# Kernel tuning notes

Hardware: AMD Instinct MI355X
Metric: run time of the kernel (lower is better)

## Reference

```python
import jax, jax.numpy as jnp
from jax import lax
import numpy as np

D_MODEL = 1024
BATCH = 4
SEQ = 8192
DEPTH = 2

N_BRANCH = 3
BRANCH_DIM = D_MODEL
CONV_DIM = BRANCH_DIM
CONV_WIDTH = 3
MLSTM_HEADS = 8
MLSTM_DV = BRANCH_DIM // MLSTM_HEADS
MLSTM_DK = MLSTM_DV // 2
MLSTM_CHUNK = 128
GATE_CAP = 15.0
MLA_NOPE = 128
MLA_ROPE = 64
MLA_V = 128
MLA_HEADS = BRANCH_DIM // MLA_V
Q_LORA = D_MODEL // 4
KV_LORA = D_MODEL // 8
ROPE_BASE = 10000.0
ATTN_BLOCK = 128
D_FF = 4 * D_MODEL
NORM_EPS = 1e-6

IN_SPLITS = (
    CONV_DIM, CONV_DIM, CONV_DIM,
    MLSTM_HEADS * MLSTM_DK, MLSTM_HEADS * MLSTM_DK,
    MLSTM_HEADS * MLSTM_DV, MLSTM_HEADS * MLSTM_DV,
    MLSTM_HEADS, MLSTM_HEADS,
    Q_LORA, KV_LORA, MLA_ROPE,
    N_BRANCH * D_MODEL,
)
IN_DIM = (3 * CONV_DIM + 2 * MLSTM_HEADS * MLSTM_DK + 2 * MLSTM_HEADS * MLSTM_DV + 2 * MLSTM_HEADS
          + Q_LORA + KV_LORA + MLA_ROPE + N_BRANCH * D_MODEL)


def rms_norm(x, g):
    xf = x.astype(jnp.float32)
    y = xf * lax.rsqrt(jnp.mean(xf * xf, axis=-1, keepdims=True) + NORM_EPS)
    return (y * g.astype(jnp.float32)).astype(x.dtype)


def rope_tables(positions):
    inv_freq = ROPE_BASE ** (-jnp.arange(0, MLA_ROPE, 2, dtype=jnp.float32) / MLA_ROPE)
    ang = positions.astype(jnp.float32)[..., None] * inv_freq
    return jnp.cos(ang), jnp.sin(ang)


def apply_rope(x, cos, sin):
    half = MLA_ROPE // 2
    xf = x.astype(jnp.float32)
    x1, x2 = xf[..., :half], xf[..., half:]
    out = jnp.concatenate([x1 * cos - x2 * sin, x1 * sin + x2 * cos], axis=-1)
    return out.astype(x.dtype)


def split_columns(proj):
    idx = np.cumsum(np.array(IN_SPLITS))[:-1].tolist()
    return jnp.split(proj, idx, axis=-1)


def soft_cap(z):
    return GATE_CAP * jnp.tanh(z / GATE_CAP)


def short_conv_mixer(gate_b, gate_c, u, conv_w):
    z = gate_c * u
    zc = lax.conv_general_dilated(
        z, conv_w[:, None, :].astype(z.dtype), window_strides=(1,),
        padding=[(CONV_WIDTH - 1, 0)],
        dimension_numbers=('NWC', 'WIO', 'NWC'),
        feature_group_count=CONV_DIM)
    return gate_b * zc


def mlstm_mixer(q, k, v, o_pre, i_pre, f_pre, b_i, b_f, head_norm):
    bsz, seq = q.shape[:2]
    nc, L = seq // MLSTM_CHUNK, MLSTM_CHUNK
    f32 = jnp.float32

    def heads(t, d):
        return t.astype(f32).reshape(bsz, nc, L, MLSTM_HEADS, d).transpose(0, 3, 1, 2, 4)

    qh = heads(q, MLSTM_DK) * (MLSTM_DK ** -0.5)
    kh = heads(k, MLSTM_DK)
    vh = heads(v, MLSTM_DV)
    log_i = soft_cap(i_pre.astype(f32) + b_i.astype(f32))
    log_f = jax.nn.log_sigmoid(soft_cap(f_pre.astype(f32) + b_f.astype(f32)))
    log_i = log_i.reshape(bsz, nc, L, MLSTM_HEADS).transpose(0, 3, 1, 2)
    log_f = log_f.reshape(bsz, nc, L, MLSTM_HEADS).transpose(0, 3, 1, 2)

    b = jnp.cumsum(log_f, axis=-1)
    b_last = b[..., -1]
    a = b_last[..., None] - b + log_i
    m_loc = jnp.max(a, axis=-1)
    w = jnp.exp(a - m_loc[..., None])
    c_loc = jnp.einsum('bhcs,bhcsk,bhcsv->bhckv', w, kh, vh)
    n_loc = jnp.einsum('bhcs,bhcsk->bhck', w, kh)

    def step(carry, xs):
        c_st, n_st, m_st = carry
        bl, ml, cl, nl = xs
        m_new = jnp.maximum(bl + m_st, ml)
        s_old = jnp.exp(bl + m_st - m_new)
        s_loc = jnp.exp(ml - m_new)
        c_new = s_old[..., None, None] * c_st + s_loc[..., None, None] * cl
        n_new = s_old[..., None] * n_st + s_loc[..., None] * nl
        return (c_new, n_new, m_new), (c_st, n_st, m_st)

    init = (jnp.zeros((bsz, MLSTM_HEADS, MLSTM_DK, MLSTM_DV), f32),
            jnp.zeros((bsz, MLSTM_HEADS, MLSTM_DK), f32),
            jnp.zeros((bsz, MLSTM_HEADS), f32))
    xs = (jnp.moveaxis(b_last, 2, 0), jnp.moveaxis(m_loc, 2, 0),
          jnp.moveaxis(c_loc, 2, 0), jnp.moveaxis(n_loc, 2, 0))
    _, (c_prev, n_prev, m_prev) = lax.scan(step, init, xs)
    c_prev = jnp.moveaxis(c_prev, 0, 2)
    n_prev = jnp.moveaxis(n_prev, 0, 2)
    m_prev = jnp.moveaxis(m_prev, 0, 2)

    g = b + m_prev[..., None]
    d = b[..., :, None] - b[..., None, :] + log_i[..., None, :]
    causal = jnp.tril(jnp.ones((L, L), dtype=bool))
    d = jnp.where(causal, d, -jnp.inf)
    m_t = jnp.maximum(g, jnp.max(d, axis=-1))
    inter = jnp.exp(g - m_t)
    s = jnp.einsum('bhctk,bhcsk->bhcts', qh, kh) * jnp.exp(d - m_t[..., None])
    num = inter[..., None] * jnp.einsum('bhctk,bhckv->bhctv', qh, c_prev) + jnp.einsum('bhcts,bhcsv->bhctv', s, vh)
    den = inter * jnp.einsum('bhctk,bhck->bhct', qh, n_prev) + jnp.sum(s, axis=-1)
    h = num / jnp.maximum(jnp.abs(den), jnp.exp(-m_t))[..., None]
    h = h.transpose(0, 2, 3, 1, 4).reshape(bsz, seq, MLSTM_HEADS, MLSTM_DV)
    h = rms_norm(h, head_norm.reshape(MLSTM_HEADS, MLSTM_DV))
    h = h.reshape(bsz, seq, MLSTM_HEADS * MLSTM_DV) * jax.nn.sigmoid(o_pre.astype(f32))
    return h.astype(q.dtype)


def blocked_causal_attention(q, k, v):
    bsz, nh, seq, dh = q.shape
    nb = seq // ATTN_BLOCK
    scale = dh ** -0.5
    qb = q.reshape(bsz, nh, nb, ATTN_BLOCK, dh).transpose(2, 0, 1, 3, 4)
    key_idx = jnp.arange(seq)

    def one_block(args):
        qi, bi = args
        sc = jnp.einsum('bhqd,bhkd->bhqk', qi, k).astype(jnp.float32) * scale
        q_idx = bi * ATTN_BLOCK + jnp.arange(ATTN_BLOCK)
        sc = jnp.where(key_idx[None, :] <= q_idx[:, None], sc, -jnp.inf)
        p = jax.nn.softmax(sc, axis=-1)
        return jnp.einsum('bhqk,bhkd->bhqd', p.astype(v.dtype), v)

    out = lax.map(one_block, (qb, jnp.arange(nb)))
    return out.transpose(1, 2, 0, 3, 4).reshape(bsz, nh, seq, v.shape[-1])


def mla_mixer(c_q, c_kv, k_rope, q_a_norm, w_uq, kv_a_norm, w_ukv, q_norm, k_norm, cos, sin):
    bsz, seq = c_q.shape[:2]
    q = (rms_norm(c_q, q_a_norm) @ w_uq).reshape(bsz, seq, MLA_HEADS, MLA_NOPE + MLA_ROPE)
    kv = (rms_norm(c_kv, kv_a_norm) @ w_ukv).reshape(bsz, seq, MLA_HEADS, MLA_NOPE + MLA_V)
    q_nope = rms_norm(q[..., :MLA_NOPE], q_norm[:MLA_NOPE])
    q_pe = apply_rope(rms_norm(q[..., MLA_NOPE:], q_norm[MLA_NOPE:]), cos[:, :, None, :], sin[:, :, None, :])
    k_nope = rms_norm(kv[..., :MLA_NOPE], k_norm[:MLA_NOPE])
    v = kv[..., MLA_NOPE:]
    k_pe = apply_rope(rms_norm(k_rope, k_norm[MLA_NOPE:]), cos, sin)
    k_pe = jnp.broadcast_to(k_pe[:, :, None, :], (bsz, seq, MLA_HEADS, MLA_ROPE))
    qh = jnp.concatenate([q_nope, q_pe], axis=-1).transpose(0, 2, 1, 3)
    kh = jnp.concatenate([k_nope, k_pe], axis=-1).transpose(0, 2, 1, 3)
    vh = v.transpose(0, 2, 1, 3)
    o = blocked_causal_attention(qh, kh, vh)
    return o.transpose(0, 2, 1, 3).reshape(bsz, seq, MLA_HEADS * MLA_V)


def hybrid_layer(x, cos, sin, mix_norm, w_in, conv_w, b_i, b_f, head_norm,
                 q_a_norm, w_uq, kv_a_norm, w_ukv, q_norm, k_norm,
                 w_branch, w_out, mlp_norm, w_up, w_down):
    bsz, seq = x.shape[:2]
    xn = rms_norm(x, mix_norm)
    (cb, cc, cu, mq, mk, mv, mo, mi, mf, cq, ckv, krope, gate_pre) = split_columns(xn @ w_in)
    y_a = short_conv_mixer(cb, cc, cu, conv_w)
    y_b = mlstm_mixer(mq, mk, mv, mo, mi, mf, b_i, b_f, head_norm)
    y_c = mla_mixer(cq, ckv, krope, q_a_norm, w_uq, kv_a_norm, w_ukv, q_norm, k_norm, cos, sin)
    ys = jnp.stack([y_a, y_b, y_c], axis=0)
    branch = jnp.einsum('nbsc,ncd->nbsd', ys, w_branch)
    gates = jax.nn.sigmoid(gate_pre.reshape(bsz, seq, N_BRANCH, D_MODEL))
    merged = jnp.einsum('bsnd,nbsd->bsd', gates, branch)
    x = x + merged @ w_out
    h = rms_norm(x, mlp_norm)
    x = x + jnp.square(jax.nn.relu(h @ w_up)) @ w_down
    return x


def setup_inputs(seed: int = 0) -> dict:
    key = jax.random.key(seed)
    ks = jax.random.split(key, 24)
    f32 = jnp.float32

    def nrm(k, shape, scale):
        return jax.random.normal(k, shape, f32) * scale

    def gain(k, shape):
        return 1.0 + 0.1 * jax.random.normal(k, shape, f32)

    x = jax.random.normal(ks[0], (BATCH, SEQ, D_MODEL), f32)
    offsets = jax.random.randint(ks[1], (BATCH, 1), 0, 4096, dtype=jnp.int32)
    positions = (offsets + jnp.arange(SEQ, dtype=jnp.int32)[None, :]).astype(jnp.int32)
    f_bias = jnp.linspace(3.0, 6.0, MLSTM_HEADS, dtype=f32)[None, :] + 0.1 * jax.random.normal(ks[5], (DEPTH, MLSTM_HEADS), f32)
    return {
        'x': x,
        'positions': positions,
        'mix_norm': gain(ks[2], (DEPTH, D_MODEL)),
        'w_in': nrm(ks[3], (DEPTH, D_MODEL, IN_DIM), D_MODEL ** -0.5),
        'conv_w': nrm(ks[4], (DEPTH, CONV_WIDTH, CONV_DIM), CONV_WIDTH ** -0.5),
        'mlstm_igate_bias': nrm(ks[6], (DEPTH, MLSTM_HEADS), 0.1),
        'mlstm_fgate_bias': f_bias,
        'mlstm_head_norm': gain(ks[7], (DEPTH, MLSTM_HEADS * MLSTM_DV)),
        'mla_q_a_norm': gain(ks[8], (DEPTH, Q_LORA)),
        'mla_w_uq': nrm(ks[9], (DEPTH, Q_LORA, MLA_HEADS * (MLA_NOPE + MLA_ROPE)), Q_LORA ** -0.5),
        'mla_kv_a_norm': gain(ks[10], (DEPTH, KV_LORA)),
        'mla_w_ukv': nrm(ks[11], (DEPTH, KV_LORA, MLA_HEADS * (MLA_NOPE + MLA_V)), KV_LORA ** -0.5),
        'mla_q_norm': gain(ks[12], (DEPTH, MLA_NOPE + MLA_ROPE)),
        'mla_k_norm': gain(ks[13], (DEPTH, MLA_NOPE + MLA_ROPE)),
        'w_branch': nrm(ks[14], (DEPTH, N_BRANCH, BRANCH_DIM, D_MODEL), BRANCH_DIM ** -0.5),
        'w_out': nrm(ks[15], (DEPTH, D_MODEL, D_MODEL), D_MODEL ** -0.5),
        'mlp_norm': gain(ks[16], (DEPTH, D_MODEL)),
        'w_up': nrm(ks[17], (DEPTH, D_MODEL, D_FF), D_MODEL ** -0.5),
        'w_down': nrm(ks[18], (DEPTH, D_FF, D_MODEL), D_FF ** -0.5),
    }


def reference(x, positions, mix_norm, w_in, conv_w, mlstm_igate_bias, mlstm_fgate_bias,
              mlstm_head_norm, mla_q_a_norm, mla_w_uq, mla_kv_a_norm, mla_w_ukv,
              mla_q_norm, mla_k_norm, w_branch, w_out, mlp_norm, w_up, w_down):
    cos, sin = rope_tables(positions)
    for l in range(DEPTH):
        x = hybrid_layer(x, cos, sin, mix_norm[l], w_in[l], conv_w[l],
                         mlstm_igate_bias[l], mlstm_fgate_bias[l], mlstm_head_norm[l],
                         mla_q_a_norm[l], mla_w_uq[l], mla_kv_a_norm[l], mla_w_ukv[l],
                         mla_q_norm[l], mla_k_norm[l], w_branch[l], w_out[l],
                         mlp_norm[l], w_up[l], w_down[l])
    return x
```

## Files before the change

### kernel.hip

```cpp
#include <hip/hip_runtime.h>
#include <hip/hip_cooperative_groups.h>
#include <cstdio>
#include <cstdint>
namespace cg = cooperative_groups;

typedef unsigned short bf16_t;
typedef short bf16x8 __attribute__((ext_vector_type(8)));
typedef float f32x4 __attribute__((ext_vector_type(4)));

constexpr int TR = 8192;
constexpr int NBATCH = 4, NLAYER = 2;
constexpr int NIN = 9728;
constexpr int NIN_O = 9680;
constexpr float EPS = 1e-6f;
constexpr size_t LDS_BYTES = 73728;
constexpr size_t LDS_TOTAL = 2 * LDS_BYTES + 256;

constexpr size_t al256(size_t x) { return (x + 255) & ~(size_t)255; }
constexpr size_t SZ_WIN = (size_t)NIN * 1024 * 2, SZ_WUQ = 1536 * 256 * 2, SZ_WUKV = 2048 * 128 * 2, SZ_WBR = (size_t)3 * 1024 * 1024 * 2,
                 SZ_WOUT = 1024 * 1024 * 2, SZ_WUP = (size_t)4096 * 1024 * 2, SZ_WDN = (size_t)4096 * 1024 * 2;
constexpr size_t OFF_WIN = 0;
constexpr size_t OFF_WUQ = OFF_WIN + 2 * SZ_WIN;
constexpr size_t OFF_WUKV = OFF_WUQ + 2 * SZ_WUQ;
constexpr size_t OFF_WBR = OFF_WUKV + 2 * SZ_WUKV;
// ... 122 lines not shown
    G_STORE(p, 0);
    __syncthreads();
  }
#undef G_LOAD
#undef G_STORE
#undef G_COMPUTE
}

#define STG_DECL uint4 st_a0, st_a1, st_a2, st_a3, st_b0, st_b1, st_b2, st_b3
#define STG_ARGS st_a0, st_a1, st_a2, st_a3, st_b0, st_b1, st_b2, st_b3
#define STG_PARAMS uint4& st_a0, uint4& st_a1, uint4& st_a2, uint4& st_a3, uint4& st_b0, uint4& st_b1, uint4& st_b2, uint4& st_b3
__device__ __forceinline__ void g256_issue(STG_PARAMS, const bf16_t* __restrict__ A, int lda, const bf16_t* __restrict__ B, int ldb) {
  const int tid = otid512(), lrow = tid >> 3, lch = tid & 7;
  const bf16_t* a2 = A + (size_t)lrow * lda + lch * 8; const bf16_t* b2 = B + (size_t)lrow * ldb + lch * 8;
  const size_t sa = (size_t)64 * lda, sb = (size_t)64 * ldb;
  st_a0 = *(const uint4*)(a2); st_a1 = *(const uint4*)(a2 + sa); st_a2 = *(const uint4*)(a2 + 2 * sa); st_a3 = *(const uint4*)(a2 + 3 * sa);
  st_b0 = *(const uint4*)(b2); st_b1 = *(const uint4*)(b2 + sb); st_b2 = *(const uint4*)(b2 + 2 * sb); st_b3 = *(const uint4*)(b2 + 3 * sb);
}
__device__ __forceinline__ void gemm256(const bf16_t* __restrict__ A, int lda, const bf16_t* __restrict__ B, int ldb, int K, unsigned char* lds, f32x4 (&acc)[8][4], STG_PARAMS) {
  const int tid = otid512(), lane = tid & 63, wid = tid >> 6, wr = wid >> 2, wc = wid & 3, l15 = lane & 15, lg = lane >> 4;
  const int lrow = tid >> 3, lch = tid & 7;
#pragma unroll
  for (int mt = 0; mt < 8; ++mt)
#pragma unroll
    for (int nt = 0; nt < 4; ++nt) acc[mt][nt] = (f32x4){0.f, 0.f, 0.f, 0.f};
  const bf16_t* Ap = A + (size_t)lrow * lda + lch * 8;
  const bf16_t* Bp = B + (size_t)lrow * ldb + lch * 8;
  const size_t sa = (size_t)64 * lda, sb = (size_t)64 * ldb;
  const int so0 = swz8(lrow, lch);
  uint4 &pa0 = st_a0, &pa1 = st_a1, &pa2 = st_a2, &pa3 = st_a3, &pb0 = st_b0, &pb1 = st_b1, &pb2 = st_b2, &pb3 = st_b3;
#define H_LOAD(kt_) do { const bf16_t* a2 = Ap + (kt_) * 64; const bf16_t* b2 = Bp + (kt_) * 64; \
    pa0 = *(const uint4*)(a2); pa1 = *(const uint4*)(a2 + sa); pa2 = *(const uint4*)(a2 + 2 * sa); pa3 = *(const uint4*)(a2 + 3 * sa); \
    pb0 = *(const uint4*)(b2); pb1 = *(const uint4*)(b2 + sb); pb2 = *(const uint4*)(b2 + 2 * sb); pb3 = *(const uint4*)(b2 + 3 * sb); } while (0)
#define H_STORE(buf_) do { unsigned char* d_ = lds + (buf_) * 65536 + so0; \
    *(uint4*)(d_) = pa0; *(uint4*)(d_ + 8192) = pa1; *(uint4*)(d_ + 16384) = pa2; *(uint4*)(d_ + 24576) = pa3; \
    *(uint4*)(d_ + 32768) = pb0; *(uint4*)(d_ + 40960) = pb1; *(uint4*)(d_ + 49152) = pb2; *(uint4*)(d_ + 57344) = pb3; } while (0)
  const int nk = K >> 6;
  H_STORE(0);
  H_LOAD(1);
  __syncthreads();
  for (int kt = 0; kt < nk; ++kt) {
    const unsigned char* cur = lds + (kt & 1) * 65536;
    unsigned char* nx_ = lds + ((kt + 1) & 1) * 65536 + so0;
    const int k2 = kt + 2 < nk ? kt + 2 : kt;
    const bf16_t* a2 = Ap + k2 * 64; const bf16_t* b2 = Bp + k2 * 64;
#define RS_A(r, i) do { *(uint4*)(nx_ + (i) * 8192) = r; r = *(const uint4*)(a2 + (i) * sa); } while (0)
#define RS_B(r, i) do { *(uint4*)(nx_ + 32768 + (i) * 8192) = r; r = *(const uint4*)(b2 + (i) * sb); } while (0)
    {
      const unsigned char* ab = cur + swz8(wr * 128 + l15, lg);
      const unsigned char* bb = cur + 32768 + swz8(wc * 64 + l15, lg);
      const int kx = (swz8(l15, 4 + lg) - swz8(l15, lg));
      bf16x8 b0[4], b1[4], aA[4], aB[4];
#define LDB(dst, off) _Pragma("unroll") for (int nt = 0; nt < 4; ++nt) dst[nt] = *(const bf16x8*)(bb + (off) + nt * 2048)
#define LDA(dst, off, mh) _Pragma("unroll") for (int m = 0; m < 4; ++m) dst[m] = *(const bf16x8*)(ab + (off) + ((mh) * 4 + m) * 2048)
#define MMA(aX, bX, mh) _Pragma("unroll") for (int m = 0; m < 4; ++m) _Pragma("unroll") for (int nt = 0; nt < 4; ++nt) acc[(mh) * 4 + m][nt] = MFMA(bX[nt], aX[m], acc[(mh) * 4 + m][nt])
      LDB(b0, 0); LDA(aA, 0, 0);
      __builtin_amdgcn_sched_barrier(0);
      LDA(aB, 0, 1);
      RS_A(pa0, 0); RS_A(pa1, 1); RS_A(pa2, 2);
      MMA(aA, b0, 0);
      __builtin_amdgcn_sched_barrier(0);
      LDB(b1, kx); LDA(aA, kx, 0);
      RS_A(pa3, 3); RS_B(pb0, 0); RS_B(pb1, 1);
      MMA(aB, b0, 1);
      __builtin_amdgcn_sched_barrier(0);
      LDA(aB, kx, 1);
      RS_B(pb2, 2); RS_B(pb3, 3);
      MMA(aA, b1, 0);
      __builtin_amdgcn_sched_barrier(0);
      MMA(aB, b1, 1);
#undef LDB
#undef LDA
#undef MMA
    }
#undef RS_A
#undef RS_B
    __builtin_amdgcn_sched_barrier(0);
    __syncthreads();
  }
#undef H_LOAD
#undef H_STORE
}

__device__ __forceinline__ int map_in(int n) {
  if (n < 6144) return n;
  if (n < 6592) return n + 16;
  if (n < 6608) return n - 448;
  if (n < 6656) return -1;
  return n - 48;
}
__device__ __forceinline__ int map_uq(int n) { return n < 1024 ? (n >> 7) * 192 + (n & 127) : ((n - 1024) >> 6) * 192 + 128 + ((n - 1024) & 63); }
__device__ __forceinline__ int map_ukv(int n) { return n < 1024 ? (n >> 7) * 256 + (n & 127) : ((n - 1024) >> 7) * 256 + 128 + ((n - 1024) & 127); }

__device__ __forceinline__ void transpose_tile(const float* __restrict__ W, int NO, int K, bf16_t* __restrict__ out, int N, int MAP, const float* __restrict__ gain,
                               int tile, float* ldsf) {
  const int ntn = N >> 6, n0 = (tile % ntn) << 6, k0 = (tile / ntn) << 6;
  const int tl = threadIdx.x & 255;
  {
    const int r = tl >> 4, c4 = (tl & 15) * 4, n = n0 + c4;
    const int o = MAP == 0 ? n : MAP == 1 ? map_in(n) : MAP == 2 ? map_uq(n) : map_ukv(n);
#pragma unroll
    for (int i = 0; i < 4; ++i) {
      const int k = k0 + r + 16 * i;
      float4 v = o >= 0 ? *(const float4*)(W + (size_t)k * NO + o) : make_float4(0.f, 0.f, 0.f, 0.f);
      if (gain) { const float g = gain[k]; v.x *= g; v.y *= g; v.z *= g; v.w *= g; }
      *(float4*)(ldsf + (r + 16 * i) * 68 + c4) = v;
    }
  }
  __syncthreads();
  {
    const int nn = tl >> 2, kq = tl & 3;
#pragma unroll
    for (int j = 0; j < 2; ++j) {
      const int kk = (kq + 4 * j) * 8;
      uint4 o;
      o.x = pk2(ldsf[(kk + 0) * 68 + nn], ldsf[(kk + 1) * 68 + nn]); o.y = pk2(ldsf[(kk + 2) * 68 + nn], ldsf[(kk + 3) * 68 + nn]);
      o.z = pk2(ldsf[(kk + 4) * 68 + nn], ldsf[(kk + 5) * 68 + nn]); o.w = pk2(ldsf[(kk + 6) * 68 + nn], ldsf[(kk + 7) * 68 + nn]);
      *(uint4*)(out + (size_t)(n0 + nn) * K + k0 + kk) = o;
    }
  }
  __syncthreads();
}

__device__ __forceinline__ void prologue(const Params& p, unsigned char* lds) {
  const int half = ohalf();
  float* ldsf = (float*)(lds + half * LDS_BYTES);
  unsigned char* ws = ows(p.ws);
  const int G = 2 * gridDim.x, bid = 2 * blockIdx.x + half, tid = threadIdx.x & 255;
  constexpr int TL = 2432 + 96 + 64 + 768 + 256 + 1024 + 1024;
  for (int it = bid; it < 2 * TL; it += G) {
    const int l = it / TL; int r = it % TL;
    if (r < 2432) { transpose_tile(p.w_in + (size_t)l * 1024 * NIN_O, NIN_O, 1024, (bf16_t*)(ws + OFF_WIN + l * SZ_WIN), NIN, 1, p.mix_norm + l * 1024, r, ldsf); continue; }
    r -= 2432;
    if (r < 96) { transpose_tile(p.w_uq + (size_t)l * 256 * 1536, 1536, 256, (bf16_t*)(ws + OFF_WUQ + l * SZ_WUQ), 1536, 2, p.q_a_norm + l * 256, r, ldsf); continue; }
    r -= 96;
    if (r < 64) { transpose_tile(p.w_ukv + (size_t)l * 128 * 2048, 2048, 128, (bf16_t*)(ws + OFF_WUKV + l * SZ_WUKV), 2048, 3, p.kv_a_norm + l * 128, r, ldsf); continue; }
    r -= 64;
    if (r < 768) { const int br = r >> 8; transpose_tile(p.w_branch + ((size_t)l * 3 + br) * 1024 * 1024, 1024, 1024, (bf16_t*)(ws + OFF_WBR + l * SZ_WBR) + (size_t)br * 1024 * 1024, 1024, 0, nullptr, r & 255, ldsf); continue; }
    r -= 768;
    if (r < 256) { transpose_tile(p.w_out + (size_t)l * 1024 * 1024, 1024, 1024, (bf16_t*)(ws + OFF_WOUT + l * SZ_WOUT), 1024, 0, nullptr, r, ldsf); continue; }
    r -= 256;
    if (r < 1024) { transpose_tile(p.w_up + (size_t)l * 1024 * 4096, 4096, 1024, (bf16_t*)(ws + OFF_WUP + l * SZ_WUP), 4096, 0, p.mlp_norm + l * 1024, r, ldsf); continue; }
    r -= 1024;
    transpose_tile(p.w_down + (size_t)l * 4096 * 1024, 1024, 4096, (bf16_t*)(ws + OFF_WDN + l * SZ_WDN), 1024, 0, nullptr, r, ldsf);
  }
  {
    bf16_t* XB = (bf16_t*)(ws + OFF_XB); float* SSX = (float*)(ws + OFF_SSX);
    for (int it = bid; it < 16384; it += G) {
      const int t = it * 2 + (tid >> 7), c = (tid & 127) * 8;
      const float4 a = *(const float4*)(p.x + (size_t)t * 1024 + c), b = *(const float4*)(p.x + (size_t)t * 1024 + c + 4);
      uint4 o; o.x = pk2(a.x, a.y); o.y = pk2(a.z, a.w); o.z = pk2(b.x, b.y); o.w = pk2(b.z, b.w);
      *(uint4*)(XB + (size_t)t * 1024 + c) = o;
      float s = a.x * a.x + a.y * a.y + a.z * a.z + a.w * a.w + b.x * b.x + b.y * b.y + b.z * b.z + b.w * b.w;
      s += __shfl_xor(s, 1); s += __shfl_xor(s, 2); s += __shfl_xor(s, 4);
      if ((tid & 7) == 0) SSX[(size_t)t * 16 + (c >> 6)] = s;
    }
  }
  {
    float* COS = (float*)(ws + OFF_COS); float* SIN = (float*)(ws + OFF_SIN);
    for (int it = bid; it < 4096; it += G) {
      const int e = it * 256 + tid, t = e >> 5, i = e & 31;
      const float invf = (float)exp(-(double)i * (9.210340371976184 / 32.0));
      const float ang = (float)p.pos[t] * invf;
      double a = (double)ang;
      const double n = rint(a * 0.15915494309189535);
      double r = a - n * 6.283185307179586477;
// ... 550 lines not shown
#pragma unroll
        for (int mt = 0; mt < 2; ++mt)
#pragma unroll
          for (int nt = 0; nt < 4; ++nt)
#pragma unroll
            for (int jj = 0; jj < 4; ++jj)
              if (kt * 64 + nt * 16 + lg * 4 + jj > r0 + mt * 16 + l15) s[mt][nt][jj] = -INFINITY;
      }
      bf16x8 pf[2][2];
#pragma unroll
      for (int mt = 0; mt < 2; ++mt) {
        float mx = -INFINITY;
#pragma unroll
        for (int nt = 0; nt < 4; ++nt) mx = fmaxf(mx, fmaxf(fmaxf(s[mt][nt][0], s[mt][nt][1]), fmaxf(s[mt][nt][2], s[mt][nt][3])));
        mx = fmaxf(mx, __shfl_xor(mx, 16)); mx = fmaxf(mx, __shfl_xor(mx, 32));
        if (__any(mx > 8.f || mrun[mt] == -INFINITY)) {
          const float d = fmaxf(mx, 0.f);
          const float base = mrun[mt] == -INFINITY ? 0.f : mrun[mt];
          const float alpha = mrun[mt] == -INFINITY ? 0.f : __builtin_amdgcn_exp2f(-d);
          mrun[mt] = base + d;
          lsum[mt] *= alpha;
#pragma unroll
          for (int dt = 0; dt < 8; ++dt) o[mt][dt] *= alpha;
#pragma unroll
          for (int nt = 0; nt < 4; ++nt) s[mt][nt] -= d;
        }
        float rsum = 0.f;
#pragma unroll
        for (int nt = 0; nt < 4; ++nt)
#pragma unroll
          for (int jj = 0; jj < 4; ++jj) { const float pv = __builtin_amdgcn_exp2f(s[mt][nt][jj]); s[mt][nt][jj] = pv; rsum += pv; }
        lsum[mt] += rsum;
#pragma unroll
        for (int kk = 0; kk < 2; ++kk) {
          union { bf16x8 v; unsigned u[4]; } t;
          t.u[0] = pk2(s[mt][2 * kk][0], s[mt][2 * kk][1]); t.u[1] = pk2(s[mt][2 * kk][2], s[mt][2 * kk][3]);
          t.u[2] = pk2(s[mt][2 * kk + 1][0], s[mt][2 * kk + 1][1]); t.u[3] = pk2(s[mt][2 * kk + 1][2], s[mt][2 * kk + 1][3]);
          pf[mt][kk] = t.v;
        }
      }
#pragma unroll
      for (int kk = 0; kk < 2; ++kk)
#pragma unroll
        for (int dt = 0; dt < 8; ++dt) {

          union { bf16x8 v; uint2 h2[2]; } vf;
          vf.h2[0] = *(const uint2*)(lds + (kk ? vfa1 : vfa0) + dt * 2048);
          vf.h2[1] = *(const uint2*)(lds + (kk ? vfb1 : vfb0) + dt * 2048);
#pragma unroll
          for (int mt = 0; mt < 2; ++mt) o[mt][dt] = MFMA(vf.v, pf[mt][kk], o[mt][dt]);
        }
    }
  }
  __syncthreads();
  unsigned char* xr = lds0 + LDS_BYTES;
  if (half == 1) {
#pragma unroll
    for (int mt = 0; mt < 2; ++mt)
#pragma unroll
      for (int dt = 0; dt < 8; ++dt) *(f32x4*)(xr + ((mt * 8 + dt) * 256 + tid) * 16) = o[mt][dt];
    *(f32x4*)(xr + 65536 + tid * 16) = (f32x4){mrun[0], mrun[1], lsum[0], lsum[1]};
  }
  __syncthreads();
  if (half == 0) {
    const f32x4 ml = *(const f32x4*)(xr + 65536 + tid * 16);
#pragma unroll
    for (int mt = 0; mt < 2; ++mt) {
      const float m1 = ml[mt], l1 = ml[2 + mt];
      const float mn = fmaxf(mrun[mt], m1);
      const float a0 = __builtin_amdgcn_exp2f(mrun[mt] - mn), a1 = __builtin_amdgcn_exp2f(m1 - mn);
      const float inv = 1.f / red4(lsum[mt] * a0 + l1 * a1);
      const int row = r0 + mt * 16 + l15;
#pragma unroll
      for (int dt = 0; dt < 8; ++dt) {
        const f32x4 o1 = *(const f32x4*)(xr + ((mt * 8 + dt) * 256 + tid) * 16);
        o[mt][dt] = (o[mt][dt] * a0 + o1 * a1) * inv;
      }
#pragma unroll
      for (int dt = 0; dt < 8; dt += 2) st_pair(YC + (size_t)row * 1024 + h * 128 + dt * 16, o[mt][dt], o[mt][dt + 1], lg);
    }
  }
}

__device__ __forceinline__ void phase4(const Params& p, int l, unsigned char* lds0) {
  unsigned char* ws = ows(p.ws); const int half = ohalf(); unsigned char* lds = lds0 + half * LDS_BYTES;
  const bf16_t* Y = (const bf16_t*)(ws + OFF_YA); const bf16_t* WT = (const bf16_t*)(ws + OFF_WBR + l * SZ_WBR);
  const bf16_t* GATES = (const bf16_t*)(ws + OFF_GATES); bf16_t* MRG = (bf16_t*)(ws + OFF_MRG); float* MRGF = (float*)(ws + OFF_CONV);
  const int tix = otid(), lane = tix & 63, wid = tix >> 6, wr = wid >> 1, wc = wid & 1, l15 = lane & 15, lg = lane >> 4;
  for (int tile = 2 * blockIdx.x + half; tile < 64 * 8; tile += 2 * gridDim.x) {
    const int mtile = tile & 63, ntile = tile >> 6;
#pragma unroll 1
    for (int br = 0; br < 3; ++br) {
      f32x4 acc[4][4];
      gemm_core<2, 2>(Y + (size_t)br * TR * 1024 + (size_t)mtile * 128 * 1024, 1024, WT + (size_t)br * 1024 * 1024 + (size_t)ntile * 128 * 1024, 1024, 1024, lds, acc);
      const int t2 = otid(), ln2 = t2 & 63, w2 = t2 >> 6;
      const int row0 = mtile * 128 + (w2 >> 1) * 64 + (ln2 & 15), col0 = ntile * 128 + (w2 & 1) * 64 + (ln2 >> 4) * 4;
      const bf16_t* gp = GATES + (size_t)row0 * 3072 + br * 1024 + col0;
      float* fp = MRGF + (size_t)row0 * 1024 + col0;
      bf16_t* op = MRG + (size_t)row0 * 1024 + col0;
#pragma unroll
      for (int mt = 0; mt < 4; ++mt) {
#pragma unroll
        for (int nt = 0; nt < 4; ++nt) {
          const uint2 g = *(const uint2*)(gp + mt * 16 * 3072 + nt * 16);
          f32x4 v;
          v[0] = bflo(g.x) * acc[mt][nt][0]; v[1] = bfhi(g.x) * acc[mt][nt][1]; v[2] = bflo(g.y) * acc[mt][nt][2]; v[3] = bfhi(g.y) * acc[mt][nt][3];
          if (br > 0) v += *(const f32x4*)(fp + mt * 16 * 1024 + nt * 16);
          if (br < 2) *(f32x4*)(fp + mt * 16 * 1024 + nt * 16) = v; else st4bf(op + mt * 16 * 1024 + nt * 16, v[0], v[1], v[2], v[3]);
        }
        asm volatile("" ::: "memory");
      }
    }
  }
}

__device__ __forceinline__ void gemm_resid(const bf16_t* A, int K, const bf16_t* WT, const float* resid, float* R, bf16_t* XBo, float* SSo, unsigned char* lds0) {
  const int half = ohalf(); unsigned char* lds = lds0 + half * LDS_BYTES;
  const int tix = otid(), lane = tix & 63, wid = tix >> 6, wr = wid >> 1, wc = wid & 1, l15 = lane & 15, lg = lane >> 4;
  for (int tile = 2 * blockIdx.x + half; tile < 64 * 8; tile += 2 * gridDim.x) {
    const int mtile = tile & 63, ntile = tile >> 6;
    const int rbase = mtile * 128 + wr * 64, cbase = ntile * 128 + wc * 64;
    f32x4 acc[4][4];
    gemm_core<2, 2>(A + (size_t)mtile * 128 * K, K, WT + (size_t)ntile * 128 * K, K, K, lds, acc);
#pragma unroll
    for (int mt = 0; mt < 4; ++mt) {
      const int row = rbase + mt * 16 + l15;
      float s = 0.f;
#pragma unroll
      for (int nt = 0; nt < 4; ++nt) {
        const size_t off = (size_t)row * 1024 + cbase + nt * 16 + lg * 4;
        const f32x4 v = *(const f32x4*)(resid + off) + acc[mt][nt];
        *(f32x4*)(R + off) = v;
        acc[mt][nt] = v;
        if (XBo) s += v[0] * v[0] + v[1] * v[1] + v[2] * v[2] + v[3] * v[3];
      }
      if (XBo) { bf16_t* rp = XBo + (size_t)row * 1024 + cbase; st_pair(rp, acc[mt][0], acc[mt][1], lg); st_pair(rp + 32, acc[mt][2], acc[mt][3], lg); }
      if (XBo) { s = red4(s); if (lg == 0) SSo[(size_t)row * 16 + ntile * 2 + wc] = s; }
    }
  }
}

__device__ __forceinline__ void phase7(const Params& p, int l, unsigned char* lds) {
  unsigned char* ws = ows(p.ws);
  const bf16_t* XB1 = (const bf16_t*)(ws + OFF_XB1); const bf16_t* WT = (const bf16_t*)(ws + OFF_WUP + l * SZ_WUP);
  const float* SS1 = (const float*)(ws + OFF_SS1); bf16_t* H = (bf16_t*)(ws + OFF_H);
  STG_DECL;
  { const int t0 = blockIdx.x < 32 * 16 ? blockIdx.x : 0; g256_issue(STG_ARGS, XB1 + (size_t)(t0 & 31) * 256 * 1024, 1024, WT + (size_t)(t0 >> 5) * 256 * 1024, 1024); }
  for (int tile = blockIdx.x; tile < 32 * 16; tile += gridDim.x) {
    const int mtile = tile & 31, ntile = tile >> 5;
    f32x4 acc[8][4];
    gemm256(XB1 + (size_t)mtile * 256 * 1024, 1024, WT + (size_t)ntile * 256 * 1024, 1024, 1024, lds, acc, STG_ARGS);
    { const int nx = tile + (int)gridDim.x < 32 * 16 ? tile + (int)gridDim.x : tile;
      g256_issue(STG_ARGS, XB1 + (size_t)(nx & 31) * 256 * 1024, 1024, WT + (size_t)(nx >> 5) * 256 * 1024, 1024); }
    const int tix = otid512(), lane = tix & 63, wid = tix >> 6, l15 = lane & 15, lg = lane >> 4;
    const int rbase = mtile * 256 + (wid >> 2) * 128, cbase = ntile * 256 + (wid & 3) * 64;
#pragma unroll
    for (int mt = 0; mt < 8; ++mt) {
      const int row = rbase + mt * 16 + l15;
      const float4* sp = (const float4*)(SS1 + (size_t)row * 16);
      const float4 a = sp[0], b2 = sp[1], c = sp[2], d = sp[3];
      const float s = (a.x + a.y + a.z + a.w) + (b2.x + b2.y + b2.z + b2.w) + (c.x + c.y + c.z + c.w) + (d.x + d.y + d.z + d.w);
      const float r = rsqrtf(s * (1.f / 1024.f) + EPS);
#pragma unroll
      for (int nt = 0; nt < 4; ++nt) {
        f32x4 v = acc[mt][nt] * r;
#pragma unroll
        for (int jj = 0; jj < 4; ++jj) { const float t = fmaxf(v[jj], 0.f); v[jj] = t * t; }
        acc[mt][nt] = v;
      }
      { bf16_t* rp = H + (size_t)row * 4096 + cbase;
        st_pair(rp, acc[mt][0], acc[mt][1], lg); st_pair(rp + 32, acc[mt][2], acc[mt][3], lg); }
    }
  }
}

#define XB_TMO      128
#define XB_XCNT(j)  (256  + 64 * (j))
#define XB_XSUB(j)  (1280 + 64 * (j))
#define XB_XGEN(j)  (2304 + 64 * (j))
#define XB_TOP      3328
#define XB_TOPGEN   3392
#define XCD_BAR_WORDS 3456
#define XB_SPIN_CAP (1u << 18)
#define LAS __attribute__((address_space(3)))

__device__ __forceinline__ unsigned xb_ld(unsigned* p)              { return __hip_atomic_load(p, __ATOMIC_RELAXED, __HIP_MEMORY_SCOPE_AGENT); }
__device__ __forceinline__ unsigned xb_add(unsigned* p, unsigned v) { return __hip_atomic_fetch_add(p, v, __ATOMIC_RELAXED, __HIP_MEMORY_SCOPE_AGENT); }
__device__ __forceinline__ unsigned xb_xcc_id() { return (unsigned)__builtin_amdgcn_s_getreg((3 << 11) | 20) & 0xFu; }
#define XB_SPIN(cond, bar) do { unsigned _sp = 0; while (cond) { __builtin_amdgcn_s_sleep(1); \
    if ((++_sp & 255u) == 0u) { if (xb_ld(&(bar)[XB_TMO])) break; if (_sp > XB_SPIN_CAP) { atomicAdd(&(bar)[XB_TMO], 1u); break; } } } } while (0)

struct XcdBarrier {
    unsigned* bar; unsigned x;
    volatile LAS unsigned* st;
};

__device__ __forceinline__ XcdBarrier xcd_barrier_post(unsigned* bar, volatile LAS unsigned* st) {
    XcdBarrier b; b.bar = bar; b.x = xb_xcc_id(); b.st = st;
    if (threadIdx.x == 0) (void)xb_add(&bar[XB_XCNT(b.x)], 1u);
    return b;
}
__device__ __forceinline__ void xcd_barrier_complete(unsigned* bar, unsigned x, unsigned& nloc, unsigned& nx) {
    const unsigned G = gridDim.x * gridDim.y * gridDim.z;
    unsigned sum, cnt, mine, sp = 0u;
    for (;;) {
        sum = 0u; cnt = 0u; mine = 0u;
// ... 112 lines not shown
```

Baseline: 7.499 ms.

## Use 256x128 block-wide GEMM tiles for branch merge and residual projections

Adds a gemm256x128 routine in which all 512 threads of a block cooperate on a 256x128 output tile with double-buffered LDS, replacing the per-half 128x128 tiles in phase4 and gemm_resid. In phase4 the three gated branch products are also accumulated in registers, so the fp32 merge scratch buffer is no longer written and re-read between branches. This cuts global traffic and the number of B-tile loads. The cost is fewer tiles (256) to spread across the grid, which can hurt load balance, and more register pressure from the extra accumulator set.

```diff
diff --git a/kernel.hip b/kernel.hip
--- a/kernel.hip
+++ b/kernel.hip
@@ -228,6 +228,64 @@
 #undef H_STORE
 }
 
+__device__ __forceinline__ void gemm256x128(const bf16_t* __restrict__ A, int lda, const bf16_t* __restrict__ B, int ldb, int K, unsigned char* lds, f32x4 (&acc)[4][4]) {
+  const int tid = otid512(), lane = tid & 63, wid = tid >> 6, wr = wid >> 1, wc = wid & 1, l15 = lane & 15, lg = lane >> 4;
+  const int lrow = tid >> 3, lch = tid & 7;
+#pragma unroll
+  for (int mt = 0; mt < 4; ++mt)
+#pragma unroll
+    for (int nt = 0; nt < 4; ++nt) acc[mt][nt] = (f32x4){0.f, 0.f, 0.f, 0.f};
+  const bf16_t* Ap = A + (size_t)lrow * lda + lch * 8;
+  const bf16_t* Bp = B + (size_t)lrow * ldb + lch * 8;
+  const size_t sa = (size_t)64 * lda, sb = (size_t)64 * ldb;
+  const int so0 = swz8(lrow, lch);
+  uint4 pa0, pa1, pa2, pa3, pb0, pb1;
+  const int nk = K >> 6;
+  pa0 = *(const uint4*)(Ap); pa1 = *(const uint4*)(Ap + sa); pa2 = *(const uint4*)(Ap + 2 * sa); pa3 = *(const uint4*)(Ap + 3 * sa);
+  pb0 = *(const uint4*)(Bp); pb1 = *(const uint4*)(Bp + sb);
+  { unsigned char* d_ = lds + so0;
+    *(uint4*)(d_) = pa0; *(uint4*)(d_ + 8192) = pa1; *(uint4*)(d_ + 16384) = pa2; *(uint4*)(d_ + 24576) = pa3;
+    *(uint4*)(d_ + 32768) = pb0; *(uint4*)(d_ + 40960) = pb1; }
+  pa0 = *(const uint4*)(Ap + 64); pa1 = *(const uint4*)(Ap + sa + 64); pa2 = *(const uint4*)(Ap + 2 * sa + 64); pa3 = *(const uint4*)(Ap + 3 * sa + 64);
+  pb0 = *(const uint4*)(Bp + 64); pb1 = *(const uint4*)(Bp + sb + 64);
+  __syncthreads();
+  const int abo = swz8(wr * 64 + l15, lg), bbo = 32768 + swz8(wc * 64 + l15, lg);
+  const int kx = (swz8(l15, 4 + lg) - swz8(l15, lg));
+  for (int kt = 0; kt < nk; ++kt) {
+    const unsigned char* cur = lds + (kt & 1) * 49152;
+    unsigned char* nx_ = lds + ((kt + 1) & 1) * 49152 + so0;
+    const int k2 = kt + 2 < nk ? kt + 2 : kt;
+    const bf16_t* a2 = Ap + k2 * 64; const bf16_t* b2 = Bp + k2 * 64;
+    bf16x8 a0[4], b0[4], a1[4], b1[4];
+#pragma unroll
+    for (int m = 0; m < 4; ++m) a0[m] = *(const bf16x8*)(cur + abo + m * 2048);
+#pragma unroll
+    for (int n = 0; n < 4; ++n) b0[n] = *(const bf16x8*)(cur + bbo + n * 2048);
+    __builtin_amdgcn_sched_barrier(0);
+#pragma unroll
+    for (int m = 0; m < 4; ++m) a1[m] = *(const bf16x8*)(cur + abo + kx + m * 2048);
+#pragma unroll
+    for (int n = 0; n < 4; ++n) b1[n] = *(const bf16x8*)(cur + bbo + kx + n * 2048);
+    *(uint4*)(nx_) = pa0; pa0 = *(const uint4*)(a2);
+    *(uint4*)(nx_ + 8192) = pa1; pa1 = *(const uint4*)(a2 + sa);
+    *(uint4*)(nx_ + 16384) = pa2; pa2 = *(const uint4*)(a2 + 2 * sa);
+#pragma unroll
+    for (int m = 0; m < 4; ++m)
+#pragma unroll
+      for (int n = 0; n < 4; ++n) acc[m][n] = MFMA(b0[n], a0[m], acc[m][n]);
+    __builtin_amdgcn_sched_barrier(0);
+    *(uint4*)(nx_ + 24576) = pa3; pa3 = *(const uint4*)(a2 + 3 * sa);
+    *(uint4*)(nx_ + 32768) = pb0; pb0 = *(const uint4*)(b2);
+    *(uint4*)(nx_ + 40960) = pb1; pb1 = *(const uint4*)(b2 + sb);
+#pragma unroll
+    for (int m = 0; m < 4; ++m)
+#pragma unroll
+      for (int n = 0; n < 4; ++n) acc[m][n] = MFMA(b1[n], a1[m], acc[m][n]);
+    __builtin_amdgcn_sched_barrier(0);
+    __syncthreads();
+  }
+}
+
 __device__ __forceinline__ int map_in(int n) {
   if (n < 6144) return n;
   if (n < 6592) return n + 16;
@@ -944,46 +1002,49 @@
   }
 }
 
-__device__ __forceinline__ void phase4(const Params& p, int l, unsigned char* lds0) {
-  unsigned char* ws = ows(p.ws); const int half = ohalf(); unsigned char* lds = lds0 + half * LDS_BYTES;
+__device__ __forceinline__ void phase4(const Params& p, int l, unsigned char* lds) {
+  unsigned char* ws = ows(p.ws);
   const bf16_t* Y = (const bf16_t*)(ws + OFF_YA); const bf16_t* WT = (const bf16_t*)(ws + OFF_WBR + l * SZ_WBR);
-  const bf16_t* GATES = (const bf16_t*)(ws + OFF_GATES); bf16_t* MRG = (bf16_t*)(ws + OFF_MRG); float* MRGF = (float*)(ws + OFF_CONV);
-  const int tix = otid(), lane = tix & 63, wid = tix >> 6, wr = wid >> 1, wc = wid & 1, l15 = lane & 15, lg = lane >> 4;
-  for (int tile = 2 * blockIdx.x + half; tile < 64 * 8; tile += 2 * gridDim.x) {
-    const int mtile = tile & 63, ntile = tile >> 6;
+  const bf16_t* GATES = (const bf16_t*)(ws + OFF_GATES); bf16_t* MRG = (bf16_t*)(ws + OFF_MRG);
+  for (int tile = blockIdx.x; tile < 32 * 8; tile += gridDim.x) {
+    const int mtile = tile & 31, ntile = tile >> 5;
+    f32x4 macc[4][4];
+#pragma unroll
+    for (int mt = 0; mt < 4; ++mt)
+#pragma unroll
+      for (int nt = 0; nt < 4; ++nt) macc[mt][nt] = (f32x4){0.f, 0.f, 0.f, 0.f};
 #pragma unroll 1
     for (int br = 0; br < 3; ++br) {
       f32x4 acc[4][4];
-      gemm_core<2, 2>(Y + (size_t)br * TR * 1024 + (size_t)mtile * 128 * 1024, 1024, WT + (size_t)br * 1024 * 1024 + (size_t)ntile * 128 * 1024, 1024, 1024, lds, acc);
-      const int t2 = otid(), ln2 = t2 & 63, w2 = t2 >> 6;
-      const int row0 = mtile * 128 + (w2 >> 1) * 64 + (ln2 & 15), col0 = ntile * 128 + (w2 & 1) * 64 + (ln2 >> 4) * 4;
+      gemm256x128(Y + (size_t)br * TR * 1024 + (size_t)mtile * 256 * 1024, 1024, WT + (size_t)br * 1024 * 1024 + (size_t)ntile * 128 * 1024, 1024, 1024, lds, acc);
+      const int t2 = otid512(), ln2 = t2 & 63, w2 = t2 >> 6;
+      const int row0 = mtile * 256 + (w2 >> 1) * 64 + (ln2 & 15), col0 = ntile * 128 + (w2 & 1) * 64 + (ln2 >> 4) * 4;
       const bf16_t* gp = GATES + (size_t)row0 * 3072 + br * 1024 + col0;
-      float* fp = MRGF + (size_t)row0 * 1024 + col0;
-      bf16_t* op = MRG + (size_t)row0 * 1024 + col0;
-#pragma unroll
-      for (int mt = 0; mt < 4; ++mt) {
+#pragma unroll
+      for (int mt = 0; mt < 4; ++mt)
 #pragma unroll
         for (int nt = 0; nt < 4; ++nt) {
           const uint2 g = *(const uint2*)(gp + mt * 16 * 3072 + nt * 16);
-          f32x4 v;
-          v[0] = bflo(g.x) * acc[mt][nt][0]; v[1] = bfhi(g.x) * acc[mt][nt][1]; v[2] = bflo(g.y) * acc[mt][nt][2]; v[3] = bfhi(g.y) * acc[mt][nt][3];
-          if (br > 0) v += *(const f32x4*)(fp + mt * 16 * 1024 + nt * 16);
-          if (br < 2) *(f32x4*)(fp + mt * 16 * 1024 + nt * 16) = v; else st4bf(op + mt * 16 * 1024 + nt * 16, v[0], v[1], v[2], v[3]);
+          macc[mt][nt][0] += bflo(g.x) * acc[mt][nt][0]; macc[mt][nt][1] += bfhi(g.x) * acc[mt][nt][1];
+          macc[mt][nt][2] += bflo(g.y) * acc[mt][nt][2]; macc[mt][nt][3] += bfhi(g.y) * acc[mt][nt][3];
         }
-        asm volatile("" ::: "memory");
-      }
-    }
-  }
-}
-
-__device__ __forceinline__ void gemm_resid(const bf16_t* A, int K, const bf16_t* WT, const float* resid, float* R, bf16_t* XBo, float* SSo, unsigned char* lds0) {
-  const int half = ohalf(); unsigned char* lds = lds0 + half * LDS_BYTES;
-  const int tix = otid(), lane = tix & 63, wid = tix >> 6, wr = wid >> 1, wc = wid & 1, l15 = lane & 15, lg = lane >> 4;
-  for (int tile = 2 * blockIdx.x + half; tile < 64 * 8; tile += 2 * gridDim.x) {
-    const int mtile = tile & 63, ntile = tile >> 6;
-    const int rbase = mtile * 128 + wr * 64, cbase = ntile * 128 + wc * 64;
+    }
+    {
+      const int t2 = otid512(), ln2 = t2 & 63, w2 = t2 >> 6, lg2 = ln2 >> 4;
+      bf16_t* op = MRG + (size_t)(mtile * 256 + (w2 >> 1) * 64 + (ln2 & 15)) * 1024 + ntile * 128 + (w2 & 1) * 64;
+#pragma unroll
+      for (int mt = 0; mt < 4; ++mt) { st_pair(op + mt * 16 * 1024, macc[mt][0], macc[mt][1], lg2); st_pair(op + mt * 16 * 1024 + 32, macc[mt][2], macc[mt][3], lg2); }
+    }
+  }
+}
+
+__device__ __forceinline__ void gemm_resid(const bf16_t* A, int K, const bf16_t* WT, const float* resid, float* R, bf16_t* XBo, float* SSo, unsigned char* lds) {
+  for (int tile = blockIdx.x; tile < 32 * 8; tile += gridDim.x) {
+    const int mtile = tile & 31, ntile = tile >> 5;
     f32x4 acc[4][4];
-    gemm_core<2, 2>(A + (size_t)mtile * 128 * K, K, WT + (size_t)ntile * 128 * K, K, K, lds, acc);
+    gemm256x128(A + (size_t)mtile * 256 * K, K, WT + (size_t)ntile * 128 * K, K, K, lds, acc);
+    const int tix = otid512(), lane = tix & 63, wid = tix >> 6, wr = wid >> 1, wc = wid & 1, l15 = lane & 15, lg = lane >> 4;
+    const int rbase = mtile * 256 + wr * 64, cbase = ntile * 128 + wc * 64;
 #pragma unroll
     for (int mt = 0; mt < 4; ++mt) {
       const int row = rbase + mt * 16 + l15;
```

After: 7.098 ms. 1.06x faster.
